# Kernel optimization log

Measured on AMD Instinct MI355X. Metric: run time of the kernel, lower is better.

## Reference

```python
import jax
import jax.numpy as jnp
from jax import lax

D_MODEL = 1024
BATCH = 32
SEQ = 2048
DEPTH = 2

N_EVEN = (DEPTH + 1) // 2
N_ODD = DEPTH // 2
RMS_EPS = 1e-6

MLA_HEADS = 8
MLA_NOPE = 64
MLA_ROPE = 32
MLA_V = 64
Q_LORA = 384
KV_LORA = 256
ROPE_BASE = 10000.0
Q_BLOCK = 128
MLA_OUT = MLA_HEADS * MLA_V
MLA_COLS = Q_LORA + KV_LORA + MLA_ROPE

RWKV_HEAD = 64
RWKV_DIM = D_MODEL // 2
RWKV_HEADS = RWKV_DIM // RWKV_HEAD
DECAY_LORA = 64
AAA_LORA = 64
GATE_LORA = 128
RWKV_GN_EPS = RWKV_HEAD * 1e-5
RWKV_COLS = 3 * RWKV_DIM + DECAY_LORA + AAA_LORA + GATE_LORA
IN_EVEN = MLA_COLS + RWKV_COLS
MIX_EVEN = MLA_OUT + RWKV_DIM

HG_K = 128
HG_HEADS = D_MODEL // HG_K
HG_V = D_MODEL // HG_HEADS
HG_QK_DIM = HG_HEADS * HG_K
HG_V_DIM = HG_HEADS * HG_V
HG_CHUNK = 32
IN_ODD = 2 * HG_QK_DIM + 2 * HG_V_DIM

FFN_HIDDEN = -(-8 * D_MODEL // (3 * 256)) * 256


def rms_norm(x, gain, eps=RMS_EPS):
    xf = x.astype(jnp.float32)
    y = xf * lax.rsqrt(jnp.mean(xf * xf, axis=-1, keepdims=True) + eps)
    return (y * gain.astype(jnp.float32)).astype(x.dtype)


def modulate(h, shift, scale):
    return h * (1 + scale[:, None, :]) + shift[:, None, :]


def rope(x, cos, sin):
    x1, x2 = jnp.split(x, 2, axis=-1)
    return jnp.concatenate([x1 * cos - x2 * sin, x1 * sin + x2 * cos], axis=-1)


def mla_mix(p, positions, q_norm, w_uq, kv_norm, w_ukv):
    B, S, _ = p.shape
    c_q, c_kv, k_rope = jnp.split(p, [Q_LORA, Q_LORA + KV_LORA], axis=-1)
    q = (rms_norm(c_q, q_norm) @ w_uq).reshape(B, S, MLA_HEADS, MLA_NOPE + MLA_ROPE)
    q_nope, q_rope = q[..., :MLA_NOPE], q[..., MLA_NOPE:]
    kv = (rms_norm(c_kv, kv_norm) @ w_ukv).reshape(B, S, MLA_HEADS, MLA_NOPE + MLA_V)
    k_nope, v = kv[..., :MLA_NOPE], kv[..., MLA_NOPE:]
    inv_freq = 1.0 / (ROPE_BASE ** (jnp.arange(0, MLA_ROPE, 2, dtype=jnp.float32) / MLA_ROPE))
    ang = positions.astype(jnp.float32)[..., None] * inv_freq
    cos, sin = jnp.cos(ang).astype(p.dtype), jnp.sin(ang).astype(p.dtype)
    q_rope = rope(q_rope, cos[:, :, None, :], sin[:, :, None, :])
    k_rope = rope(k_rope, cos, sin)
    nb = S // Q_BLOCK
    qn_b = q_nope.reshape(B, nb, Q_BLOCK, MLA_HEADS, MLA_NOPE).transpose(1, 0, 2, 3, 4)
    qr_b = q_rope.reshape(B, nb, Q_BLOCK, MLA_HEADS, MLA_ROPE).transpose(1, 0, 2, 3, 4)
    scale = (MLA_NOPE + MLA_ROPE) ** -0.5
    kpos = jnp.arange(S)

    def block(args):
        i, qn, qr = args
        s = jnp.einsum('bqhd,bkhd->bhqk', qn, k_nope) + jnp.einsum('bqhr,bkr->bhqk', qr, k_rope)
        s = s.astype(jnp.float32) * scale
        qpos = i * Q_BLOCK + jnp.arange(Q_BLOCK)
        s = jnp.where(kpos[None, :] <= qpos[:, None], s, -jnp.inf)
        pr = jax.nn.softmax(s, axis=-1).astype(v.dtype)
        return jnp.einsum('bhqk,bkhd->bqhd', pr, v)

    o = lax.map(block, (jnp.arange(nb), qn_b, qr_b))
    return o.transpose(1, 0, 2, 3, 4).reshape(B, S, MLA_OUT)


def token_shift(p):
    return jnp.pad(p, ((0, 0), (1, 0), (0, 0)))[:, :-1]


def rwkv7_mix(p, mu, w0, w2, a0, a2, g2, k_k, k_a, r_k, ln_w, ln_b):
    B, S, _ = p.shape
    f32 = jnp.float32
    p = p + (token_shift(p) - p) * mu
    r, k, v, w_lo, a_lo, g_lo = jnp.split(
        p, [RWKV_DIM, 2 * RWKV_DIM, 3 * RWKV_DIM, 3 * RWKV_DIM + DECAY_LORA,
            3 * RWKV_DIM + DECAY_LORA + AAA_LORA], axis=-1)
    w_log = -jax.nn.softplus(-(w0 + jnp.tanh(w_lo) @ w2)) - 0.5
    decay = jnp.exp(-jnp.exp(w_log.astype(f32)))
    a = jax.nn.sigmoid(a0 + a_lo @ a2)
    g = jax.nn.sigmoid(g_lo) @ g2

    def heads(t):
        return t.reshape(B, S, RWKV_HEADS, RWKV_HEAD).astype(f32)

    kk = heads(k * k_k)
    kk = kk / jnp.maximum(jnp.linalg.norm(kk, axis=-1, keepdims=True), 1e-12)
    k = k * (1 + (a - 1) * k_a)
    r_h, k_h, v_h, w_h, a_h = heads(r), heads(k), heads(v), heads(decay), heads(a)

    def step(state, inp):
        r_t, w_t, k_t, v_t, kk_t, a_t = inp
        sa = jnp.einsum('bhvk,bhk->bhv', state, -kk_t)
        state = (state * w_t[:, :, None, :] + sa[..., None] * (kk_t * a_t)[:, :, None, :]
                 + v_t[..., None] * k_t[:, :, None, :])
        return state, jnp.einsum('bhvk,bhk->bhv', state, r_t)

    xs = tuple(t.transpose(1, 0, 2, 3) for t in (r_h, w_h, k_h, v_h, kk, a_h))
    state0 = jnp.zeros((B, RWKV_HEADS, RWKV_HEAD, RWKV_HEAD), f32)
    _, y = lax.scan(step, state0, xs)
    y = y.transpose(1, 0, 2, 3)
    mean = jnp.mean(y, axis=-1, keepdims=True)
    var = jnp.mean(jnp.square(y - mean), axis=-1, keepdims=True)
    y = (y - mean) * lax.rsqrt(var + RWKV_GN_EPS)
    y = y * ln_w.reshape(RWKV_HEADS, RWKV_HEAD) + ln_b.reshape(RWKV_HEADS, RWKV_HEAD)
    bonus = jnp.sum(r_h * k_h * r_k, axis=-1, keepdims=True) * v_h
    y = (y + bonus).reshape(B, S, RWKV_DIM) * g
    return y.astype(p.dtype)


def hgrn2_mix(p, lb, out_norm):
    B, S, _ = p.shape
    f32 = jnp.float32
    q, f, i, g = jnp.split(p, [HG_QK_DIM, 2 * HG_QK_DIM, 2 * HG_QK_DIM + HG_V_DIM], axis=-1)
    q = jax.nn.silu(q.astype(f32))
    forget = lb + (1 - lb) * jax.nn.sigmoid(f.astype(f32))
    key = 1 - forget
    logf = jnp.log(forget)
    nc = S // HG_CHUNK

    def chunks(t, d):
        return t.reshape(B, nc, HG_CHUNK, HG_HEADS, d).transpose(1, 0, 3, 2, 4)

    causal = jnp.tril(jnp.ones((HG_CHUNK, HG_CHUNK), bool))

    def step(state, inp):
        q_c, k_c, g_c, v_c = inp
        b = jnp.cumsum(g_c, axis=2)
        o_inter = jnp.einsum('bhck,bhkv->bhcv', q_c * jnp.exp(b), state)
        diff = b[:, :, :, None, :] - b[:, :, None, :, :]
        dec = jnp.exp(jnp.where(causal[:, :, None], diff, -jnp.inf))
        attn = jnp.einsum('bhtk,bhtsk,bhsk->bhts', q_c, dec, k_c)
        o = o_inter + jnp.einsum('bhts,bhsv->bhtv', attn, v_c)
        b_last = b[:, :, -1:, :]
        state = (state * jnp.exp(b_last[:, :, 0, :, None])
                 + jnp.einsum('bhsk,bhsv->bhkv', k_c * jnp.exp(b_last - b), v_c))
        return state, o

    xs = (chunks(q, HG_K), chunks(key, HG_K), chunks(logf, HG_K), chunks(i.astype(f32), HG_V))
    state0 = jnp.zeros((B, HG_HEADS, HG_K, HG_V), f32)
    _, o = lax.scan(step, state0, xs)
    o = o.transpose(1, 0, 3, 2, 4).reshape(B, S, HG_HEADS, HG_V)
    o = rms_norm(o, out_norm).reshape(B, S, HG_V_DIM) * jax.nn.silu(g.astype(f32))
    return o.astype(p.dtype)


def swiglu(h, w_gate, w_up, w_down):
    return (jax.nn.silu(h @ w_gate) * (h @ w_up)) @ w_down


def setup_inputs(seed: int = 0) -> dict:
    key = jax.random.key(seed)
    ks = iter(jax.random.split(key, 40))
    D = D_MODEL

    def nrm(shape, scale):
        return jax.random.normal(next(ks), shape, jnp.float32) * scale

    def gain(shape):
        return 1.0 + nrm(shape, 0.02)

    x = nrm((BATCH, SEQ, D), 1.0)
    c = nrm((BATCH, D), 1.0)
    offset = jax.random.randint(next(ks), (BATCH, 1), 0, 4096, dtype=jnp.int32)
    positions = offset + jnp.arange(SEQ, dtype=jnp.int32)[None, :]
    return {
        'x': x,
        'c': c,
        'positions': positions,
        'ada_w': nrm((DEPTH, D, 6 * D), 0.5 * D ** -0.5),
        'ada_b': nrm((DEPTH, 6 * D), 0.02),
        'norm_mix': gain((DEPTH, D)),
        'norm_ffn': gain((DEPTH, D)),
        'w_in_even': nrm((N_EVEN, D, IN_EVEN), D ** -0.5),
        'mla_q_norm': gain((N_EVEN, Q_LORA)),
        'mla_w_uq': nrm((N_EVEN, Q_LORA, MLA_HEADS * (MLA_NOPE + MLA_ROPE)), Q_LORA ** -0.5),
        'mla_kv_norm': gain((N_EVEN, KV_LORA)),
        'mla_w_ukv': nrm((N_EVEN, KV_LORA, MLA_HEADS * (MLA_NOPE + MLA_V)), KV_LORA ** -0.5),
        'rwkv_mu': jax.random.uniform(next(ks), (N_EVEN, RWKV_COLS), jnp.float32),
        'rwkv_w0': jax.random.uniform(next(ks), (N_EVEN, RWKV_DIM), jnp.float32, -6.0, -1.0),
        'rwkv_w2': nrm((N_EVEN, DECAY_LORA, RWKV_DIM), 0.5 * DECAY_LORA ** -0.5),
        'rwkv_a0': nrm((N_EVEN, RWKV_DIM), 0.1),
        'rwkv_a2': nrm((N_EVEN, AAA_LORA, RWKV_DIM), 0.5 * AAA_LORA ** -0.5),
        'rwkv_g2': nrm((N_EVEN, GATE_LORA, RWKV_DIM), GATE_LORA ** -0.5),
        'rwkv_k_k': 0.85 + nrm((N_EVEN, RWKV_DIM), 0.05),
        'rwkv_k_a': 1.0 + nrm((N_EVEN, RWKV_DIM), 0.05),
        'rwkv_r_k': nrm((N_EVEN, RWKV_HEADS, RWKV_HEAD), 0.1),
        'rwkv_ln_w': gain((N_EVEN, RWKV_DIM)),
        'rwkv_ln_b': nrm((N_EVEN, RWKV_DIM), 0.02),
        'w_out_even': nrm((N_EVEN, MIX_EVEN, D), MIX_EVEN ** -0.5),
        'w_in_odd': nrm((N_ODD, D, IN_ODD), D ** -0.5),
        'hg_lb_logits': nrm((DEPTH, HG_QK_DIM), 0.5),
        'hg_out_norm': gain((N_ODD, HG_V)),
        'w_out_odd': nrm((N_ODD, HG_V_DIM, D), HG_V_DIM ** -0.5),
        'ffn_w_gate': nrm((DEPTH, D, FFN_HIDDEN), D ** -0.5),
        'ffn_w_up': nrm((DEPTH, D, FFN_HIDDEN), D ** -0.5),
        'ffn_w_down': nrm((DEPTH, FFN_HIDDEN, D), FFN_HIDDEN ** -0.5),
        'final_norm': gain((D,)),
    }

# ... rest of the reference not shown
```

## Files before the change

### kernel.hip

```cpp
#include <hip/hip_runtime.h>
#include <hip/hip_cooperative_groups.h>
#include <cstdio>
#include <cstdint>
namespace cg = cooperative_groups;

#define LAS __attribute__((address_space(3)))
typedef unsigned short bf16_t;
typedef short bf16x8 __attribute__((ext_vector_type(8)));
typedef float f32x4 __attribute__((ext_vector_type(4)));
typedef float f32x2 __attribute__((ext_vector_type(2)));
typedef float f32x16 __attribute__((ext_vector_type(16)));
typedef unsigned u32x4 __attribute__((ext_vector_type(4)));
typedef unsigned u32x2 __attribute__((ext_vector_type(2)));
typedef __bf16 bf16x2_t __attribute__((ext_vector_type(2)));

constexpr int D = 1024, NB = 32, S = 2048, T = NB * S;
constexpr int IN_EVEN = 2464, IN_EVEN_P = 2560, RW_OFF = 672;
constexpr int FF = 2816, IN_ODD = 4096;
constexpr int NTHREADS = 512, NWAVES = 8;
constexpr int LDS_BYTES = 147456;
constexpr float QSCALE = 0.10206207261596577f * 1.4426950408889634f;

constexpr size_t MiB = 1u << 20;
constexpr size_t WS_MOD = 0;
// ... 815 lines not shown
            const f32x4 x0 = MFMA16(xa, tb0, ((f32x4){0.f, 0.f, 0.f, 0.f})), x1 = MFMA16(xa, tb1, ((f32x4){0.f, 0.f, 0.f, 0.f}));
#pragma unroll
            for (int r = 0; r < 4; ++r) { *(LAS bf16_t*)(W + RA_ZLO + (16 * mt + 4 * g + r) * 80 + i * 2) = f2bf(x0[r]); *(LAS bf16_t*)(W + RA_ZLO + (16 * mt + 4 * g + r) * 80 + (16 + i) * 2) = f2bf(x1[r]); }
        }
    }
    asm volatile("s_waitcnt lgkmcnt(0)" ::: "memory");
    {
        bf16x8 xa[6];
#pragma unroll
        for (int mt = 0; mt < 6; ++mt) xa[mt] = lds16(W + RA_ZLO + (16 * mt + i) * 80 + 16 * g);
#pragma unroll 1
        for (int nt = 0; nt < 6; ++nt) {
            const unsigned li = launder_((unsigned)i), lg8 = launder_((unsigned)(8 * g));
            const bf16x8 bb = lds16(W + (nt < 2 ? RA_N1T + (16 * nt + i) * 80 : RA_AT + (16 * (nt - 2) + i) * 80) + 16 * g);
            if (nt < 2) {
                const int t = 16 * nt + i;
#pragma unroll
                for (int mt = 0; mt < 6; ++mt) {
                    const f32x4 o = MFMA16(xa[mt], bb, ((f32x4){0.f, 0.f, 0.f, 0.f}));
                    if (mt < 4) { const u32x2 rk = *(const LAS u32x2*)(W + RA_EHI + t * 144 + (16 * mt + 4 * g) * 2);
                        const float q0 = __uint_as_float(rk.x << 16) - o[0], q1 = __uint_as_float(rk.x & 0xffff0000u) - o[1], q2 = __uint_as_float(rk.y << 16) - o[2], q3 = __uint_as_float(rk.y & 0xffff0000u) - o[3];
                        *(u32x2*)(X + RX_QT + 32 * mt + nt * 2048 + (li * 128u + lg8)) = (u32x2){pk2(q0, q1), pk2(q2, q3)}; }
                    else { float n2[4];
#pragma unroll
                        for (int r = 0; r < 4; ++r) n2[r] = *(const LAS float*)(W + RA_ELO + ((16 * (mt - 4) + 4 * g + r) * 32 + t) * 4);
                        *(u32x2*)(X + RX_WYT + 32 * (mt - 4) + nt * 1024 + (li * 64u + lg8)) = (u32x2){pk2(n2[0] - o[0], n2[1] - o[1]), pk2(n2[2] - o[2], n2[3] - o[3])}; }
                }
            } else {
                const int kp = 16 * (nt - 2) + i; const float ccn = *(const LAS float*)(W + RA_CC + 4 * kp);
#pragma unroll
                for (int mt = 0; mt < 6; ++mt) {
                    const f32x4 o = MFMA16(xa[mt], bb, ((f32x4){0.f, 0.f, 0.f, 0.f}));
                    if (mt < 4) *(u32x2*)(X + RX_NGT + 32 * mt + (nt - 2) * 2048 + (li * 128u + lg8)) = (u32x2){pk2(-o[0] * ccn, -o[1] * ccn), pk2(-o[2] * ccn, -o[3] * ccn)};
                    else { float kc[4];
#pragma unroll
                        for (int r = 0; r < 4; ++r) kc[r] = bf2f(*(const LAS bf16_t*)(W + RA_ZHI + (16 * (mt - 4) + 4 * g + r) * 144 + 2 * kp));
                        *(u32x2*)(X + RX_HT + 32 * (mt - 4) + (nt - 2) * 1024 + (li * 64u + lg8)) = (u32x2){pk2((kc[0] - o[0]) * ccn, (kc[1] - o[1]) * ccn), pk2((kc[2] - o[2]) * ccn, (kc[3] - o[3]) * ccn)}; }
                }
            }
        }
    }
}

__device__ __forceinline__ void rwkv_chunked_bh(const Ctx& F, int b, int h) {
    const bf16_t* proj = (const bf16_t*)(F.ws + WS_BIG); const bf16_t* LO = (const bf16_t*)(F.ws + WS_LORA);
    bf16_t* Y = (bf16_t*)(F.ws + WS_HB);
    unsigned char* XS = F.ws + WS_AP + (size_t)F.bid * (RG * RX_BYTES);
    LAS unsigned char* L = F.lds;
    const int lane = lane_id_(), w = F.wid, i = lane & 15, g = lane >> 4, col = h * 64 + lane;
    const int vt = w >> 1, kh = w & 1;
    const float mu_v = F_mu[1024 + col], ln_w = F_ln_w[col], ln_b = F_ln_b[col];
    f32x4 sT[2] = {(f32x4){0.f, 0.f, 0.f, 0.f}, (f32x4){0.f, 0.f, 0.f, 0.f}};
#pragma unroll 1
    for (int grp = 0; grp < S / 32 / RG; ++grp) {
        __syncthreads();
        if (w < RG) rwkv_phaseA(F, L + w * RA_BYTES, XS + w * RX_BYTES, b, h, grp * RG + w);
        asm volatile("s_waitcnt vmcnt(0) lgkmcnt(0)" ::: "memory");
        __syncthreads();
#pragma unroll 1
        for (int cc = 0; cc < RG; ++cc) {
            const int c = grp * RG + cc; const unsigned char* X = XS + cc * RX_BYTES;
            bf16x8 ng[2][2], hf[2], qf[2], wyf, vf; f32x4 c4[2];
            const unsigned o128 = launder_((unsigned)(i * 128 + 16 * g)), o64 = launder_((unsigned)(i * 64 + 16 * g)), ulane = launder_((unsigned)lane);
#pragma unroll
            for (int q = 0; q < 2; ++q) { const int kt = 2 * kh + q;
                ng[q][0] = glb16(X + RX_NGT + 16 * kt * 128 + o128); ng[q][1] = glb16(X + RX_NGT + 16 * kt * 128 + 64 + o128);
                hf[q] = glb16(X + RX_HT + 16 * kt * 64 + o64); c4[q] = *(const f32x4*)(X + RX_CC + 16 * kt * 4 + (unsigned)(16 * g)); }
            qf[0] = glb16(X + RX_QT + 16 * kh * 128 + o128); qf[1] = glb16(X + RX_QT + 16 * kh * 128 + 64 + o128);
            wyf = glb16(X + RX_WYT + 16 * kh * 64 + o64); vf = glb16(X + RX_VT + 16 * vt * 64 + o64);
            bf16_t pv0[4], pv1[4], gq[4]; float bon[4];
#pragma unroll
            for (int j = 0; j < 4; ++j) { const int t = c * 32 + w + 8 * j; const size_t row = (size_t)b * S + t; const bf16_t* p = proj + row * IN_EVEN_P + RW_OFF + 1024 + h * 64; const unsigned ul = ulane;
                pv0[j] = p[ul]; pv1[j] = t > 0 ? (p - IN_EVEN_P)[ul] : (bf16_t)0; gq[j] = (LO + row * 1536 + 1024 + h * 64)[ul]; bon[j] = *(const float*)(X + RX_BON + 4 * (w + 8 * j)); }
#pragma unroll
            for (int q = 0; q < 2; ++q) *(LAS u32x2*)(L + RB_SB + (16 * vt + i) * 144 + (16 * (2 * kh + q) + 4 * g) * 2) = (u32x2){pk2(sT[q][0], sT[q][1]), pk2(sT[q][2], sT[q][3])};
            __syncthreads();
            const bf16x8 bs0 = lds16(L + RB_SB + (16 * vt + i) * 144 + (8 * g) * 2), bs1 = lds16(L + RB_SB + (16 * vt + i) * 144 + (32 + 8 * g) * 2);
            f32x4 y = MFMA16(qf[0], bs0, ((f32x4){0.f, 0.f, 0.f, 0.f})); y = MFMA16(qf[1], bs1, y); y = MFMA16(wyf, vf, y);
#pragma unroll
            for (int q = 0; q < 2; ++q) { f32x4 a = sT[q] * c4[q]; a = MFMA16(ng[q][0], bs0, a); a = MFMA16(ng[q][1], bs1, a); sT[q] = MFMA16(hf[q], vf, a); }
#pragma unroll
            for (int r = 0; r < 4; ++r) *(LAS float*)(L + RB_YL + ((16 * kh + 4 * g + r) * 64 + 16 * vt + i) * 4) = y[r];
            __syncthreads();
#pragma unroll
            for (int j = 0; j < 4; ++j) {
                const int tl = w + 8 * j; const size_t row = (size_t)b * S + c * 32 + tl;
                const float yv = *(const LAS float*)(L + RB_YL + (tl * 64 + lane) * 4);
                const float s1 = wave_sum_fast(yv), s2 = wave_sum_fast(yv * yv);
                const float mean = s1 * (1.0f / 64.f), var = fmaxf(s2 * (1.0f / 64.f) - mean * mean, 0.f);
                const float yn = (yv - mean) * (1.0f / sqrtf(var + 64e-5f)) * ln_w + ln_b;
                float v = bf2f(pv0[j]); v += (bf2f(pv1[j]) - v) * mu_v;
                (Y + row * D + 512 + h * 64)[ulane] = f2bf((yn + bon[j] * v) * bf2f(gq[j]));
            }
        }
    }
    __syncthreads();
}

constexpr int HC = 32;
__device__ __forceinline__ void hgrn_bh(const Ctx& F, int b, int h) {
    const bf16_t* proj = (const bf16_t*)(F.ws + WS_BIG); const float* lb = (const float*)(F.ws + WS_LB);
    bf16_t* Y = (bf16_t*)(F.ws + WS_HB);
    LAS float* Ql = (LAS float*)F.lds; LAS float* Fl = Ql + HC * 128; LAS float* Il = Fl + HC * 128; LAS float* Ol = Il + HC * 128;
    const int tid = (F.wid * 64 + lane_id_()), lane = lane_id_(), w = F.wid, kg = lane & 15, vq = lane >> 4;
    const int pk_ = tid & 127; const float lbk = lb[h * 128 + pk_];
    const float gn0 = F_hg_norm[lane], gn1 = F_hg_norm[64 + lane];
    float st[8][4];
#pragma unroll
    for (int i = 0; i < 8; ++i)
#pragma unroll
        for (int j = 0; j < 4; ++j) st[i][j] = 0.f;
    for (int ch = 0; ch < S / HC; ++ch) {
        const int t0 = ch * HC;
#pragma unroll
        for (int i = 0; i < HC / 4; ++i) {
            const int tl = (tid >> 7) + 4 * i; const size_t row = (size_t)b * S + t0 + tl;
            const bf16_t* p = proj + row * IN_ODD + h * 128 + pk_;
            Ql[tl * 128 + pk_] = siluf_(bf2f(p[0])); Fl[tl * 128 + pk_] = lbk + (1.0f - lbk) * sigmoidf_(bf2f(p[1024])); Il[tl * 128 + pk_] = bf2f(p[2048]);
        }
        __syncthreads();
#pragma unroll 2
        for (int tl = 0; tl < HC; ++tl) {
            const f32x4 f0 = *(const LAS f32x4*)(Fl + tl * 128 + 8 * kg), f1 = *(const LAS f32x4*)(Fl + tl * 128 + 8 * kg + 4);
            const f32x4 q0 = *(const LAS f32x4*)(Ql + tl * 128 + 8 * kg), q1 = *(const LAS f32x4*)(Ql + tl * 128 + 8 * kg + 4);
            const f32x4 i4 = *(const LAS f32x4*)(Il + tl * 128 + 16 * w + 4 * vq);
            f32x4 o = {0.f, 0.f, 0.f, 0.f};
#pragma unroll
            for (int kk = 0; kk < 8; ++kk) { const float f = kk < 4 ? f0[kk & 3] : f1[kk & 3], q = kk < 4 ? q0[kk & 3] : q1[kk & 3], kv = 1.0f - f;
#pragma unroll
                for (int vv = 0; vv < 4; ++vv) { st[kk][vv] = st[kk][vv] * f + kv * i4[vv]; o[vv] += q * st[kk][vv]; } }
#pragma unroll
            for (int vv = 0; vv < 4; ++vv) o[vv] = reduce16(o[vv]);
            if (kg == 0) *(LAS f32x4*)(Ol + tl * 128 + 16 * w + 4 * vq) = o;
        }
        __syncthreads();
#pragma unroll
        for (int i = 0; i < HC / 8; ++i) {
            const int tl = w + 8 * i; const size_t row = (size_t)b * S + t0 + tl;
            const float oa = Ol[tl * 128 + lane], ob = Ol[tl * 128 + 64 + lane];
            const float rstd = 1.0f / sqrtf(wave_sum(oa * oa + ob * ob) * (1.0f / 128.f) + 1e-6f);
            const bf16_t* gp = proj + row * IN_ODD + 3072 + h * 128;
            Y[row * D + h * 128 + lane] = f2bf(oa * rstd * gn0 * siluf_(bf2f(gp[lane])));
            Y[row * D + h * 128 + 64 + lane] = f2bf(ob * rstd * gn1 * siluf_(bf2f(gp[64 + lane])));
        }
        __syncthreads();
    }
}


constexpr int HQP = 272, HTP = 80, HOP = 528;
constexpr int H_QM = 0, H_KM = 8704, H_KD = 17408, H_VT = 27648, H_EM = 37888, H_EL = 38400, H_PART = 38912, H_O = 40960;
__device__ __forceinline__ bf16x8 ld_frag2(const LAS unsigned char* p) { const u32x2 a = *(const LAS u32x2*)p, b = *(const LAS u32x2*)(p + 32); const u32x4 v = {a.x, a.y, b.x, b.y}; return __builtin_bit_cast(bf16x8, v); }
__device__ __forceinline__ bf16x8 pack8(const f32x4 a, const f32x4 b) { const u32x4 v = {pk2(a[0], a[1]), pk2(a[2], a[3]), pk2(b[0], b[1]), pk2(b[2], b[3])}; return __builtin_bit_cast(bf16x8, v); }
__device__ __forceinline__ void hgrn_chunked_bh(const Ctx& F, int b, int h) {
    const bf16_t* proj = (const bf16_t*)(F.ws + WS_BIG); const float* lb = (const float*)(F.ws + WS_LB);
    bf16_t* Y = (bf16_t*)(F.ws + WS_HB);
    LAS unsigned char* L = F.lds;
    const int lane = lane_id_(), w = F.wid, tid = w * 64 + lane, c16 = lane & 15, g = lane >> 4;
    const int pt = lane & 31, phalf = lane >> 5, k0 = 16 * w + 8 * phalf;
    float lb8[8];
    { const f32x4 l0 = *(const f32x4*)(lb + h * 128 + k0), l1 = *(const f32x4*)(lb + h * 128 + k0 + 4); lb8[0] = l0[0]; lb8[1] = l0[1]; lb8[2] = l0[2]; lb8[3] = l0[3]; lb8[4] = l1[0]; lb8[5] = l1[1]; lb8[6] = l1[2]; lb8[7] = l1[3]; }
    const float gn0 = F_hg_norm[lane], gn1 = F_hg_norm[64 + lane];
    f32x4 st[8];
#pragma unroll
    for (int i = 0; i < 8; ++i) st[i] = (f32x4){0.f, 0.f, 0.f, 0.f};
    u32x4 rq, rf, rv;
    { const bf16_t* p = proj + ((size_t)b * S + pt) * IN_ODD + h * 128 + k0; rq = *(const u32x4*)p; rf = *(const u32x4*)(p + 1024); rv = *(const u32x4*)(p + 2048); }
    for (int c = 0; c < S / 32; ++c) {
        {
            float q[8], fv[8], Bv[8], kk[8];
            unpack8(rq, q); unpack8(rf, fv);
#pragma unroll
            for (int e = 0; e < 8; ++e) {
                const float f = lb8[e] + (1.0f - lb8[e]) * sigmoidf_(fv[e]); kk[e] = 1.0f - f;
                float x = __logf(f);
                x += __int_as_float(__builtin_amdgcn_update_dpp(0, __float_as_int(x), 0x111, 0xf, 0xf, false));
                x += __int_as_float(__builtin_amdgcn_update_dpp(0, __float_as_int(x), 0x112, 0xf, 0xf, false));
                x += __int_as_float(__builtin_amdgcn_update_dpp(0, __float_as_int(x), 0x114, 0xf, 0xf, false));
                x += __int_as_float(__builtin_amdgcn_update_dpp(0, __float_as_int(x), 0x118, 0xf, 0xf, false));
                x += __int_as_float(__builtin_amdgcn_update_dpp(0, __float_as_int(x), 0x142, 0xa, 0xf, false));
                Bv[e] = x;
            }
            LAS float* PW = (LAS float*)(L + H_PART);
            if (pt == 15) { *(LAS f32x4*)(PW + k0) = (f32x4){Bv[0], Bv[1], Bv[2], Bv[3]}; *(LAS f32x4*)(PW + k0 + 4) = (f32x4){Bv[4], Bv[5], Bv[6], Bv[7]}; }
            if (pt == 31) { *(LAS f32x4*)(PW + 128 + k0) = (f32x4){Bv[0], Bv[1], Bv[2], Bv[3]}; *(LAS f32x4*)(PW + 128 + k0 + 4) = (f32x4){Bv[4], Bv[5], Bv[6], Bv[7]}; }
            asm volatile("s_waitcnt lgkmcnt(0)" ::: "memory");
            const f32x4 m0 = *(const LAS f32x4*)(PW + k0), m1 = *(const LAS f32x4*)(PW + k0 + 4), e0 = *(const LAS f32x4*)(PW + 128 + k0), e1 = *(const LAS f32x4*)(PW + 128 + k0 + 4);
            float qm[8], km[8], kd[8];
#pragma unroll
            for (int e = 0; e < 8; ++e) { const float bmid = e < 4 ? m0[e & 3] : m1[e & 3], blast = e < 4 ? e0[e & 3] : e1[e & 3];
                const float ex = __expf(fminf(fmaxf(Bv[e] - bmid, -60.f), 60.f));
                qm[e] = q[e] * ex; km[e] = kk[e] * __builtin_amdgcn_rcpf(ex); kd[e] = km[e] * __expf(blast - bmid);
                if (pt == 31) { ((LAS float*)(L + H_EM))[k0 + e] = __expf(bmid); ((LAS float*)(L + H_EL))[k0 + e] = __expf(blast); } }
            *(LAS u32x4*)(L + H_QM + pt * HQP + 2 * k0) = (u32x4){pk2(qm[0], qm[1]), pk2(qm[2], qm[3]), pk2(qm[4], qm[5]), pk2(qm[6], qm[7])};
            *(LAS u32x4*)(L + H_KM + pt * HQP + 2 * k0) = (u32x4){pk2(km[0], km[1]), pk2(km[2], km[3]), pk2(km[4], km[5]), pk2(km[6], km[7])};
#pragma unroll
            for (int e = 0; e < 8; ++e) { *(LAS bf16_t*)(L + H_KD + (k0 + e) * HTP + 2 * pt) = f2bf(kd[e]);
                const unsigned wv = rv[e >> 1]; *(LAS bf16_t*)(L + H_VT + (k0 + e) * HTP + 2 * pt) = (bf16_t)((e & 1) ? (wv >> 16) : (wv & 0xffffu)); }
        }
        if (c + 1 < S / 32) { const bf16_t* p = proj + ((size_t)b * S + 32 * (c + 1) + pt) * IN_ODD + h * 128 + k0; rq = *(const u32x4*)p; rf = *(const u32x4*)(p + 1024); rv = *(const u32x4*)(p + 2048); }
        bf16_t gq[4][2];
#pragma unroll
        for (int i = 0; i < 4; ++i) { const bf16_t* gp = proj + ((size_t)b * S + 32 * c + w + 8 * i) * IN_ODD + 3072 + h * 128; gq[i][0] = gp[lane]; gq[i][1] = gp[64 + lane]; }
        __syncthreads();
        {
            bf16x8 qf[4][2];
#pragma unroll
            for (int s = 0; s < 4; ++s)
#pragma unroll
                for (int nt = 0; nt < 2; ++nt) qf[s][nt] = ld_frag2(L + H_QM + (c16 + 16 * nt) * HQP + (32 * s + 4 * g) * 2);
            f32x4 at[2][2];
#pragma unroll
            for (int mt = 0; mt < 2; ++mt)
#pragma unroll
                for (int nt = 0; nt < 2; ++nt) at[mt][nt] = (f32x4){0.f, 0.f, 0.f, 0.f};
#pragma unroll
            for (int s = 0; s < 4; ++s)
#pragma unroll
                for (int mt = 0; mt < 2; ++mt) { const bf16x8 ka = ld_frag2(L + H_KM + (c16 + 16 * mt) * HQP + (32 * s + 4 * g) * 2);
#pragma unroll
                    for (int nt = 0; nt < 2; ++nt) at[mt][nt] = __builtin_amdgcn_mfma_f32_16x16x32_bf16(ka, qf[s][nt], at[mt][nt], 0, 0, 0); }
#pragma unroll
            for (int mt = 0; mt < 2; ++mt)
#pragma unroll
                for (int nt = 0; nt < 2; ++nt)
#pragma unroll
                    for (int r = 0; r < 4; ++r) if (16 * mt + 4 * g + r > c16 + 16 * nt) at[mt][nt][r] = 0.f;
            f32x4 oT[2] = {(f32x4){0.f, 0.f, 0.f, 0.f}, (f32x4){0.f, 0.f, 0.f, 0.f}};
#pragma unroll
            for (int s = 0; s < 4; ++s) {
                const f32x4 e0 = *(const LAS f32x4*)(L + H_EM + (32 * s + 4 * g) * 4), e1 = *(const LAS f32x4*)(L + H_EM + (32 * s + 16 + 4 * g) * 4);
                const bf16x8 sA = pack8(st[2 * s] * e0, st[2 * s + 1] * e1);
#pragma unroll
                for (int nt = 0; nt < 2; ++nt) oT[nt] = __builtin_amdgcn_mfma_f32_16x16x32_bf16(sA, qf[s][nt], oT[nt], 0, 0, 0);
            }
            const bf16x8 vA = ld_frag2(L + H_VT + (16 * w + c16) * HTP + 8 * g);
#pragma unroll
            for (int nt = 0; nt < 2; ++nt) oT[nt] = __builtin_amdgcn_mfma_f32_16x16x32_bf16(vA, pack8(at[0][nt], at[1][nt]), oT[nt], 0, 0, 0);
#pragma unroll
            for (int mt = 0; mt < 8; ++mt) { const f32x4 el = *(const LAS f32x4*)(L + H_EL + (16 * mt + 4 * g) * 4);
                const bf16x8 kdA = ld_frag2(L + H_KD + (16 * mt + c16) * HTP + 8 * g);
                st[mt] = __builtin_amdgcn_mfma_f32_16x16x32_bf16(kdA, vA, st[mt] * el, 0, 0, 0); }
#pragma unroll
            for (int nt = 0; nt < 2; ++nt) *(LAS f32x4*)(L + H_O + (c16 + 16 * nt) * HOP + (16 * w + 4 * g) * 4) = oT[nt];
        }
        __syncthreads();
#pragma unroll
        for (int i = 0; i < 4; ++i) {
            const int tl = w + 8 * i; const size_t row = (size_t)b * S + 32 * c + tl;
            const float oa = *(const LAS float*)(L + H_O + tl * HOP + 4 * lane), ob = *(const LAS float*)(L + H_O + tl * HOP + 4 * (64 + lane));
            const float rstd = 1.0f / sqrtf(wave_sum(oa * oa + ob * ob) * (1.0f / 128.f) + 1e-6f);
            Y[row * D + h * 128 + lane] = f2bf(oa * rstd * gn0 * bf2f(gq[i][0]));
            Y[row * D + h * 128 + 64 + lane] = f2bf(ob * rstd * gn1 * bf2f(gq[i][1]));
        }
    }
    __syncthreads();
}

__device__ __forceinline__ void final_norm_phase(const Ctx& F) {
    const int ln = lane_id_();
    const bf16_t* xf = (const bf16_t*)(F.ws + WS_XF);
    const int gw = F.bid * NWAVES + F.wid, NGW = F.G * NWAVES;
    float ga[2][8];
#pragma unroll
    for (int j = 0; j < 2; ++j)
#pragma unroll
        for (int h = 0; h < 2; ++h) { const f32x4 g = *(const f32x4*)(F_final_norm + 8 * ln + 512 * j + 4 * h);
#pragma unroll
            for (int e = 0; e < 4; ++e) ga[j][4 * h + e] = g[e]; }
    for (int ch = gw; ch < T / 4; ch += NGW) {
        u32x4 raw[4][2]; float s[4];
#pragma unroll
        for (int u = 0; u < 4; ++u)
#pragma unroll
            for (int j = 0; j < 2; ++j) raw[u][j] = *(const u32x4*)(xf + (size_t)(4 * ch + u) * D + 8 * ln + 512 * j);
#pragma unroll
        for (int u = 0; u < 4; ++u) { s[u] = 0.f;
#pragma unroll
            for (int j = 0; j < 2; ++j) { float f[8]; unpack8(raw[u][j], f);
#pragma unroll
                for (int e = 0; e < 8; ++e) s[u] += f[e] * f[e]; }
            s[u] = wave_sum_fast(s[u]); }
#pragma unroll
        for (int u = 0; u < 4; ++u) { const float rstd = 1.0f / sqrtf(s[u] * (1.0f / D) + 1e-6f); float* xr = F.out + (size_t)(4 * ch + u) * D;
#pragma unroll
            for (int j = 0; j < 2; ++j) { float f[8]; unpack8(raw[u][j], f);
                *(f32x4*)(xr + 8 * ln + 512 * j) = (f32x4){f[0] * rstd * ga[j][0], f[1] * rstd * ga[j][1], f[2] * rstd * ga[j][2], f[3] * rstd * ga[j][3]};
                *(f32x4*)(xr + 8 * ln + 512 * j + 4) = (f32x4){f[4] * rstd * ga[j][4], f[5] * rstd * ga[j][5], f[6] * rstd * ga[j][6], f[7] * rstd * ga[j][7]}; } }
    }
}

#define XB_TMO      128
#define XB_XCNT(j)  (256  + 64 * (j))
#define XB_XSUB(j)  (1280 + 64 * (j))
#define XB_XGEN(j)  (2304 + 64 * (j))
#define XB_TOP      3328
#define XB_TOPGEN   3392
#define XCD_BAR_WORDS 3456
#define XB_SPIN_CAP (1u << 22)
__device__ __forceinline__ unsigned xb_ld(unsigned* p)              { return __hip_atomic_load(p, __ATOMIC_RELAXED, __HIP_MEMORY_SCOPE_AGENT); }
__device__ __forceinline__ unsigned xb_add(unsigned* p, unsigned v) { return __hip_atomic_fetch_add(p, v, __ATOMIC_RELAXED, __HIP_MEMORY_SCOPE_AGENT); }
__device__ __forceinline__ unsigned xb_xcc_id() { return (unsigned)__builtin_amdgcn_s_getreg((3 << 11) | 20) & 0xFu; }
#define XB_SPIN(cond, bar) do { unsigned _sp = 0; while (cond) { __builtin_amdgcn_s_sleep(1); \
    if ((++_sp & 255u) == 0u) { if (xb_ld(&(bar)[XB_TMO])) break; if (_sp > XB_SPIN_CAP) { atomicAdd(&(bar)[XB_TMO], 1u); break; } } } } while (0)
__device__ __forceinline__ void xcd_barrier_complete(unsigned* bar, unsigned x, unsigned& nloc, unsigned& nx) {
    const unsigned G = gridDim.x;
    unsigned sum, cnt, mine, sp = 0u;
    for (;;) {
        sum = 0u; cnt = 0u; mine = 0u;
#pragma unroll
        for (unsigned j = 0; j < 16; ++j) { const unsigned c = xb_ld(&bar[XB_XCNT(j)]); sum += c; cnt += (c > 0u) ? 1u : 0u; mine = (j == x) ? c : mine; }
        if (sum == G) break;
        __builtin_amdgcn_s_sleep(1);
        if ((++sp & 255u) == 0u) { if (xb_ld(&bar[XB_TMO])) break; if (sp > XB_SPIN_CAP) { atomicAdd(&bar[XB_TMO], 1u); break; } }
    }
    nloc = mine > 0u ? mine : 1u; nx = cnt > 0u ? cnt : 1u;
}
__device__ __forceinline__ void grid_bar(const Ctx& F, unsigned) {
    asm volatile("s_waitcnt vmcnt(0) lgkmcnt(0)" ::: "memory");
    __syncthreads();
    if (F.wid == 0) {
        if (lane_id_() == 0) {
            unsigned* bar = (unsigned*)(F.ws + WS_BAR);
            volatile LAS unsigned* st = (volatile LAS unsigned*)(F.lds + LDS_BYTES - 64);
            const unsigned x = xb_xcc_id();
            __builtin_amdgcn_s_waitcnt(0);
            unsigned nloc = st[0], nx = st[1];
            if (nloc == 0u) { xcd_barrier_complete(bar, x, nloc, nx); st[0] = nloc; st[1] = nx; }
            const unsigned old = xb_add(&bar[XB_XSUB(x)], 1u);
            const unsigned gen = old / nloc;
            if (old + 1u == (gen + 1u) * nloc) {
                __builtin_amdgcn_fence(__ATOMIC_RELEASE, "agent");
                asm volatile("s_waitcnt vmcnt(0)" ::: "memory");
                const unsigned og = xb_add(&bar[XB_TOP], 1u);
                const unsigned tg = og / nx;
                if (og + 1u == (tg + 1u) * nx) xb_add(&bar[XB_TOPGEN], 1u);
                else XB_SPIN(xb_ld(&bar[XB_TOPGEN]) == tg, bar);
                __builtin_amdgcn_fence(__ATOMIC_ACQUIRE, "agent");
                xb_add(&bar[XB_XGEN(x)], 1u);
                asm volatile("s_waitcnt vmcnt(0)" ::: "memory");
            } else {
                XB_SPIN(xb_ld(&bar[XB_XGEN(x)]) == gen, bar);
                __builtin_amdgcn_fence(__ATOMIC_ACQUIRE, "agent");
                asm volatile("s_waitcnt vmcnt(0)" ::: "memory");
            }
        }
    }
    __syncthreads();
}

__global__ void __launch_bounds__(NTHREADS) fwd_mega(Args args) {
    extern __shared__ __attribute__((aligned(16))) unsigned char lds_raw[];
    cg::grid_group grid = cg::this_grid();
    Ctx F;
    F.lds = (LAS unsigned char*)lds_raw; F.G = gridDim.x; F.bid = blockIdx.x; F.wid = __builtin_amdgcn_readfirstlane(threadIdx.x >> 6);
    F.out = args.out; F.ws = args.ws;
    unsigned char* ws = args.ws;
    if (threadIdx.x < 2) ((LAS unsigned*)(F.lds + LDS_BYTES - 64))[threadIdx.x] = 0u;
    if (threadIdx.x == 0) (void)xb_add((unsigned*)(ws + WS_BAR) + XB_XCNT(xb_xcc_id()), 1u);
    __syncthreads();
    const float* mod = (const float*)(ws + WS_MOD);
    bf16_t* HB = (bf16_t*)(ws + WS_HB); bf16_t* BIG = (bf16_t*)(ws + WS_BIG);
    bf16_t* XA = (bf16_t*)args.out; bf16_t* XF = (bf16_t*)(ws + WS_XF);
    const int lo = args.ph_lo, hi = args.ph_hi;
    int ph = 0; unsigned nbar = 0;
#define PHASE_BEGIN if (lo <= ph && ph < hi) { { unsigned long long ta_ = (unsigned long long)__builtin_amdgcn_kernarg_segment_ptr(); asm volatile("" : "+s"(ta_)); F.in = (const __attribute__((address_space(4))) unsigned long long*)ta_; }
#define PHASE_END   if (ph + 1 < hi) { if (ph == 0) grid.sync(); else for (int rb = 0; rb < REP_BAR; ++rb) grid_bar(F, (++nbar) * (unsigned)F.G); } } ++ph;
    pg8::StaticOrder SO;

#ifndef REP_NORM
#define REP_NORM 1
#endif
#ifndef REP_GEMM
#define REP_GEMM 1
#endif
#ifndef REP_P0
#define REP_P0 1
#endif
#ifndef REP_BAR
#define REP_BAR 1
#endif
#ifndef REP_ATTN
#define REP_ATTN 1
#endif
#ifndef REP_RWKV
#define REP_RWKV 1
#endif
#ifndef REP_HGRN
#define REP_HGRN 1
#endif
    PHASE_BEGIN for (int rep = 0; rep < REP_P0; ++rep) p0_prologue(F); PHASE_END
    PHASE_BEGIN for (int rep = 0; rep < REP_NORM; ++rep) norm_mod_phase(F, F_x, F_norm_mix, mod + 0 * 1024, mod + 1 * 1024); PHASE_END
    PHASE_BEGIN { pg8::Gemm g{HB, (const bf16_t*)(ws + WS_WINE)}; SO.init(T, IN_EVEN_P, F.G, F.bid);
        pg8::EpiBf16 E{BIG, IN_EVEN_P}; for (int rep = 0; rep < REP_GEMM; ++rep) pg8::gemm_phase<pg8::EpiBf16, true, 1024, 1024, 1024>(F.lds, F.wid, g, SO, E); } PHASE_END
    PHASE_BEGIN for (int rep = 0; rep < REP_NORM; ++rep) prep_even_phase(F); PHASE_END
    PHASE_BEGIN {
        { pg8::Gemm g{BIG, (const bf16_t*)(ws + WS_WUQ)}; SO.init(T, 768, F.G, F.bid);
          pg8::EpiQ E{(bf16_t*)(ws + WS_Q), (const float*)(ws + WS_STATS), (const float*)(ws + WS_CS)}; pg8::gemm_phase<pg8::EpiQ, true, 384, IN_EVEN_P, 384>(F.lds, F.wid, g, SO, E); }
        { pg8::Gemm g{BIG + 384, (const bf16_t*)(ws + WS_WUKV)}; SO.init(T, 1024, F.G, F.bid);
          pg8::EpiKV E{(bf16_t*)(ws + WS_KH), (bf16_t*)(ws + WS_VH), (const float*)(ws + WS_STATS)}; pg8::gemm_phase<pg8::EpiKV, true, 256, IN_EVEN_P, 256>(F.lds, F.wid, g, SO, E); }
        { pg8::Gemm g{(const bf16_t*)(ws + WS_AP), (const bf16_t*)(ws + WS_WLORA)}; SO.init(T, 1536, F.G, F.bid);
          pg8::EpiBf16 E{(bf16_t*)(ws + WS_LORA), 1536}; pg8::gemm_phase<pg8::EpiBf16, true, 256, 256, 256>(F.lds, F.wid, g, SO, E); }
    } PHASE_END
    PHASE_BEGIN { for (int it = F.bid; it < 256; it += F.G) for (int rep = 0; rep < REP_ATTN; ++rep) attn_bh(F, it >> 3, it & 7);
                  asm volatile("" ::: "memory");
                  for (int it = F.bid; it < 256; it += F.G) for (int rep = 0; rep < REP_RWKV; ++rep) rwkv_chunked_bh(F, it >> 3, it & 7); } PHASE_END
    PHASE_BEGIN { pg8::Gemm g{HB, (const bf16_t*)(ws + WS_WOUTE)}; SO.init(T, 1024, F.G, F.bid);
        pg8::EpiRes<false> E{F_x, XA, mod + 2 * 1024}; pg8::gemm_phase<pg8::EpiRes<false>, true, 1024, 1024, 1024>(F.lds, F.wid, g, SO, E); } PHASE_END
// ... 42 lines not shown
```

Baseline: 5.188 ms.

## Double-buffer HGRN2 chunk LDS and defer output normalization by one chunk

```diff
diff --git a/kernel.hip b/kernel.hip
--- a/kernel.hip
+++ b/kernel.hip
@@ -991,6 +991,17 @@
 constexpr int H_QM = 0, H_KM = 8704, H_KD = 17408, H_VT = 27648, H_EM = 37888, H_EL = 38400, H_PART = 38912, H_O = 40960;
 __device__ __forceinline__ bf16x8 ld_frag2(const LAS unsigned char* p) { const u32x2 a = *(const LAS u32x2*)p, b = *(const LAS u32x2*)(p + 32); const u32x4 v = {a.x, a.y, b.x, b.y}; return __builtin_bit_cast(bf16x8, v); }
 __device__ __forceinline__ bf16x8 pack8(const f32x4 a, const f32x4 b) { const u32x4 v = {pk2(a[0], a[1]), pk2(a[2], a[3]), pk2(b[0], b[1]), pk2(b[2], b[3])}; return __builtin_bit_cast(bf16x8, v); }
+constexpr int HSTG = 57856;
+__device__ __forceinline__ void hgrn_post(const Ctx& F, const LAS unsigned char* Lp, bf16_t* Y, int b, int h, int c, int w, int lane, float gn0, float gn1, const bf16_t (&gq)[4][2]) {
+#pragma unroll
+    for (int i = 0; i < 4; ++i) {
+        const int tl = w + 8 * i; const size_t row = (size_t)b * S + 32 * c + tl;
+        const float oa = *(const LAS float*)(Lp + H_O + tl * HOP + 4 * lane), ob = *(const LAS float*)(Lp + H_O + tl * HOP + 4 * (64 + lane));
+        const float rstd = 1.0f / sqrtf(wave_sum_fast(oa * oa + ob * ob) * (1.0f / 128.f) + 1e-6f);
+        Y[row * D + h * 128 + lane] = f2bf(oa * rstd * gn0 * bf2f(gq[i][0]));
+        Y[row * D + h * 128 + 64 + lane] = f2bf(ob * rstd * gn1 * bf2f(gq[i][1]));
+    }
+}
 __device__ __forceinline__ void hgrn_chunked_bh(const Ctx& F, int b, int h) {
     const bf16_t* proj = (const bf16_t*)(F.ws + WS_BIG); const float* lb = (const float*)(F.ws + WS_LB);
     bf16_t* Y = (bf16_t*)(F.ws + WS_HB);
@@ -1005,7 +1016,9 @@
     for (int i = 0; i < 8; ++i) st[i] = (f32x4){0.f, 0.f, 0.f, 0.f};
     u32x4 rq, rf, rv;
     { const bf16_t* p = proj + ((size_t)b * S + pt) * IN_ODD + h * 128 + k0; rq = *(const u32x4*)p; rf = *(const u32x4*)(p + 1024); rv = *(const u32x4*)(p + 2048); }
+    bf16_t gqp[4][2] = {};
     for (int c = 0; c < S / 32; ++c) {
+        LAS unsigned char* const Ls = L + (c & 1) * HSTG;
         {
             float q[8], fv[8], Bv[8], kk[8];
             unpack8(rq, q); unpack8(rf, fv);
@@ -1020,7 +1033,7 @@
                 x += __int_as_float(__builtin_amdgcn_update_dpp(0, __float_as_int(x), 0x142, 0xa, 0xf, false));
                 Bv[e] = x;
             }
-            LAS float* PW = (LAS float*)(L + H_PART);
+            LAS float* PW = (LAS float*)(Ls + H_PART);
             if (pt == 15) { *(LAS f32x4*)(PW + k0) = (f32x4){Bv[0], Bv[1], Bv[2], Bv[3]}; *(LAS f32x4*)(PW + k0 + 4) = (f32x4){Bv[4], Bv[5], Bv[6], Bv[7]}; }
             if (pt == 31) { *(LAS f32x4*)(PW + 128 + k0) = (f32x4){Bv[0], Bv[1], Bv[2], Bv[3]}; *(LAS f32x4*)(PW + 128 + k0 + 4) = (f32x4){Bv[4], Bv[5], Bv[6], Bv[7]}; }
             asm volatile("s_waitcnt lgkmcnt(0)" ::: "memory");
@@ -1030,12 +1043,12 @@
             for (int e = 0; e < 8; ++e) { const float bmid = e < 4 ? m0[e & 3] : m1[e & 3], blast = e < 4 ? e0[e & 3] : e1[e & 3];
                 const float ex = __expf(fminf(fmaxf(Bv[e] - bmid, -60.f), 60.f));
                 qm[e] = q[e] * ex; km[e] = kk[e] * __builtin_amdgcn_rcpf(ex); kd[e] = km[e] * __expf(blast - bmid);
-                if (pt == 31) { ((LAS float*)(L + H_EM))[k0 + e] = __expf(bmid); ((LAS float*)(L + H_EL))[k0 + e] = __expf(blast); } }
-            *(LAS u32x4*)(L + H_QM + pt * HQP + 2 * k0) = (u32x4){pk2(qm[0], qm[1]), pk2(qm[2], qm[3]), pk2(qm[4], qm[5]), pk2(qm[6], qm[7])};
-            *(LAS u32x4*)(L + H_KM + pt * HQP + 2 * k0) = (u32x4){pk2(km[0], km[1]), pk2(km[2], km[3]), pk2(km[4], km[5]), pk2(km[6], km[7])};
-#pragma unroll
-            for (int e = 0; e < 8; ++e) { *(LAS bf16_t*)(L + H_KD + (k0 + e) * HTP + 2 * pt) = f2bf(kd[e]);
-                const unsigned wv = rv[e >> 1]; *(LAS bf16_t*)(L + H_VT + (k0 + e) * HTP + 2 * pt) = (bf16_t)((e & 1) ? (wv >> 16) : (wv & 0xffffu)); }
+                if (pt == 31) { ((LAS float*)(Ls + H_EM))[k0 + e] = __expf(bmid); ((LAS float*)(Ls + H_EL))[k0 + e] = __expf(blast); } }
+            *(LAS u32x4*)(Ls + H_QM + pt * HQP + 2 * k0) = (u32x4){pk2(qm[0], qm[1]), pk2(qm[2], qm[3]), pk2(qm[4], qm[5]), pk2(qm[6], qm[7])};
+            *(LAS u32x4*)(Ls + H_KM + pt * HQP + 2 * k0) = (u32x4){pk2(km[0], km[1]), pk2(km[2], km[3]), pk2(km[4], km[5]), pk2(km[6], km[7])};
+#pragma unroll
+            for (int e = 0; e < 8; ++e) { *(LAS bf16_t*)(Ls + H_KD + (k0 + e) * HTP + 2 * pt) = f2bf(kd[e]);
+                const unsigned wv = rv[e >> 1]; *(LAS bf16_t*)(Ls + H_VT + (k0 + e) * HTP + 2 * pt) = (bf16_t)((e & 1) ? (wv >> 16) : (wv & 0xffffu)); }
         }
         if (c + 1 < S / 32) { const bf16_t* p = proj + ((size_t)b * S + 32 * (c + 1) + pt) * IN_ODD + h * 128 + k0; rq = *(const u32x4*)p; rf = *(const u32x4*)(p + 1024); rv = *(const u32x4*)(p + 2048); }
         bf16_t gq[4][2];
@@ -1047,7 +1060,7 @@
 #pragma unroll
             for (int s = 0; s < 4; ++s)
 #pragma unroll
-                for (int nt = 0; nt < 2; ++nt) qf[s][nt] = ld_frag2(L + H_QM + (c16 + 16 * nt) * HQP + (32 * s + 4 * g) * 2);
+                for (int nt = 0; nt < 2; ++nt) qf[s][nt] = ld_frag2(Ls + H_QM + (c16 + 16 * nt) * HQP + (32 * s + 4 * g) * 2);
             f32x4 at[2][2];
 #pragma unroll
             for (int mt = 0; mt < 2; ++mt)
@@ -1056,7 +1069,7 @@
 #pragma unroll
             for (int s = 0; s < 4; ++s)
 #pragma unroll
-                for (int mt = 0; mt < 2; ++mt) { const bf16x8 ka = ld_frag2(L + H_KM + (c16 + 16 * mt) * HQP + (32 * s + 4 * g) * 2);
+                for (int mt = 0; mt < 2; ++mt) { const bf16x8 ka = ld_frag2(Ls + H_KM + (c16 + 16 * mt) * HQP + (32 * s + 4 * g) * 2);
 #pragma unroll
                     for (int nt = 0; nt < 2; ++nt) at[mt][nt] = __builtin_amdgcn_mfma_f32_16x16x32_bf16(ka, qf[s][nt], at[mt][nt], 0, 0, 0); }
 #pragma unroll
@@ -1068,31 +1081,27 @@
             f32x4 oT[2] = {(f32x4){0.f, 0.f, 0.f, 0.f}, (f32x4){0.f, 0.f, 0.f, 0.f}};
 #pragma unroll
             for (int s = 0; s < 4; ++s) {
-                const f32x4 e0 = *(const LAS f32x4*)(L + H_EM + (32 * s + 4 * g) * 4), e1 = *(const LAS f32x4*)(L + H_EM + (32 * s + 16 + 4 * g) * 4);
+                const f32x4 e0 = *(const LAS f32x4*)(Ls + H_EM + (32 * s + 4 * g) * 4), e1 = *(const LAS f32x4*)(Ls + H_EM + (32 * s + 16 + 4 * g) * 4);
                 const bf16x8 sA = pack8(st[2 * s] * e0, st[2 * s + 1] * e1);
 #pragma unroll
                 for (int nt = 0; nt < 2; ++nt) oT[nt] = __builtin_amdgcn_mfma_f32_16x16x32_bf16(sA, qf[s][nt], oT[nt], 0, 0, 0);
             }
-            const bf16x8 vA = ld_frag2(L + H_VT + (16 * w + c16) * HTP + 8 * g);
+            const bf16x8 vA = ld_frag2(Ls + H_VT + (16 * w + c16) * HTP + 8 * g);
 #pragma unroll
             for (int nt = 0; nt < 2; ++nt) oT[nt] = __builtin_amdgcn_mfma_f32_16x16x32_bf16(vA, pack8(at[0][nt], at[1][nt]), oT[nt], 0, 0, 0);
 #pragma unroll
-            for (int mt = 0; mt < 8; ++mt) { const f32x4 el = *(const LAS f32x4*)(L + H_EL + (16 * mt + 4 * g) * 4);
-                const bf16x8 kdA = ld_frag2(L + H_KD + (16 * mt + c16) * HTP + 8 * g);
+            for (int mt = 0; mt < 8; ++mt) { const f32x4 el = *(const LAS f32x4*)(Ls + H_EL + (16 * mt + 4 * g) * 4);
+                const bf16x8 kdA = ld_frag2(Ls + H_KD + (16 * mt + c16) * HTP + 8 * g);
                 st[mt] = __builtin_amdgcn_mfma_f32_16x16x32_bf16(kdA, vA, st[mt] * el, 0, 0, 0); }
 #pragma unroll
-            for (int nt = 0; nt < 2; ++nt) *(LAS f32x4*)(L + H_O + (c16 + 16 * nt) * HOP + (16 * w + 4 * g) * 4) = oT[nt];
-        }
-        __syncthreads();
-#pragma unroll
-        for (int i = 0; i < 4; ++i) {
-            const int tl = w + 8 * i; const size_t row = (size_t)b * S + 32 * c + tl;
-            const float oa = *(const LAS float*)(L + H_O + tl * HOP + 4 * lane), ob = *(const LAS float*)(L + H_O + tl * HOP + 4 * (64 + lane));
-            const float rstd = 1.0f / sqrtf(wave_sum(oa * oa + ob * ob) * (1.0f / 128.f) + 1e-6f);
-            Y[row * D + h * 128 + lane] = f2bf(oa * rstd * gn0 * bf2f(gq[i][0]));
-            Y[row * D + h * 128 + 64 + lane] = f2bf(ob * rstd * gn1 * bf2f(gq[i][1]));
-        }
-    }
+            for (int nt = 0; nt < 2; ++nt) *(LAS f32x4*)(Ls + H_O + (c16 + 16 * nt) * HOP + (16 * w + 4 * g) * 4) = oT[nt];
+        }
+        if (c > 0) hgrn_post(F, L + ((c - 1) & 1) * HSTG, Y, b, h, c - 1, w, lane, gn0, gn1, gqp);
+#pragma unroll
+        for (int i = 0; i < 4; ++i) { gqp[i][0] = gq[i][0]; gqp[i][1] = gq[i][1]; }
+    }
+    __syncthreads();
+    hgrn_post(F, L + ((S / 32 - 1) & 1) * HSTG, Y, b, h, S / 32 - 1, w, lane, gn0, gn1, gqp);
     __syncthreads();
 }
 
```

After: 5.105 ms. No clear change (-1.6%).
